# Kernel optimization log

Hardware: AMD Instinct MI355X
Metric: run time of the kernel (lower is better)

Reference implementation:

```python
import math
import jax, jax.numpy as jnp
from jax import lax

D_MODEL = 1024
BATCH = 8
SEQ = 8192
DEPTH = 2
DEC_BATCH = 16
DEC_SEQ = 2048

GRID_W = 64
Q_BLOCK = 128
HEAD_DIM = 64
EPS = 1e-6

HY_WIDTH = 512
HY_ORDER = 2
SHORT_K = 3
FILT_EMB = 33
FILT_ORDER = 64
FILT_INNER = 2
HY_FAST_DECAY = 0.3
HY_SLOW_DECAY = 1.5
HY_TARGET = 1e-2
HY_SHIFT = 0.0

GQA_HEADS = 8
GQA_KV_HEADS = 2
ROPE_THETA = 10000.0

DIFF_HEADS = 4
REL_BUCKETS = 32
REL_MAX_DIST = 128

N_BRANCH = 3
COL_SIZES = (
    (HY_ORDER + 1) * HY_WIDTH,
    HY_WIDTH,
    GQA_HEADS * HEAD_DIM,
    GQA_KV_HEADS * HEAD_DIM,
    GQA_KV_HEADS * HEAD_DIM,
    GQA_HEADS * HEAD_DIM,
    DIFF_HEADS * 2 * HEAD_DIM,
    DIFF_HEADS * 2 * HEAD_DIM,
    DIFF_HEADS * 2 * HEAD_DIM,
    DIFF_HEADS * 2 * HEAD_DIM,
)
IN_COLS = sum(COL_SIZES)
GQA_WIDTH = GQA_HEADS * HEAD_DIM
DIFF_WIDTH = DIFF_HEADS * 2 * HEAD_DIM


def rms_norm(x, g):
    xf = x.astype(jnp.float32)
    y = xf * lax.rsqrt(jnp.mean(xf * xf, axis=-1, keepdims=True) + EPS)
    return (y * g.astype(jnp.float32)).astype(x.dtype)


def split_columns(u):
    parts, start = [], 0
    for size in COL_SIZES:
        parts.append(u[..., start:start + size])
        start += size
    return parts


def axial_rope_tables(L):
    rows = L // GRID_W
    row = jnp.broadcast_to(jnp.arange(rows, dtype=jnp.float32)[:, None], (rows, GRID_W)).reshape(L)
    col = jnp.broadcast_to(jnp.arange(GRID_W, dtype=jnp.float32)[None, :], (rows, GRID_W)).reshape(L)
    n_freq = HEAD_DIM // 4
    inv_freq = ROPE_THETA ** (-jnp.arange(n_freq, dtype=jnp.float32) / n_freq)
    ang = jnp.concatenate([row[:, None] * inv_freq, col[:, None] * inv_freq], axis=-1)
    return jnp.cos(ang), jnp.sin(ang)


def apply_rope(x, cos, sin):
    half = x.shape[-1] // 2
    x1, x2 = x[..., :half], x[..., half:]
    c, s = cos[None, :, None, :], sin[None, :, None, :]
    return jnp.concatenate([x1 * c - x2 * s, x2 * c + x1 * s], axis=-1).astype(x.dtype)


def t5_bucket(rel):
    nb = REL_BUCKETS // 2
    max_exact = nb // 2
    ret = (rel > 0).astype(jnp.int32) * nb
    n = jnp.abs(rel)
    nf = jnp.maximum(n, 1).astype(jnp.float32)
    large = max_exact + (jnp.log(nf / max_exact) / math.log(REL_MAX_DIST / max_exact)
                         * (nb - max_exact)).astype(jnp.int32)
    large = jnp.minimum(large, nb - 1)
    return ret + jnp.where(n < max_exact, n, large)


def hyena_positions(L):
    t01 = jnp.linspace(0.0, 1.0, L, dtype=jnp.float32)[:, None]
    bands = (FILT_EMB - 1) // 2
    w = 2.0 * math.pi * jnp.arange(L, dtype=jnp.float32)[:, None] / L
    f = jnp.linspace(1e-4, bands - 1, bands, dtype=jnp.float32)[None, :]
    z = jnp.concatenate([t01, jnp.cos(f * w), -jnp.sin(f * w)], axis=-1)
    max_decay = math.log(HY_TARGET) / HY_FAST_DECAY
    min_decay = math.log(HY_TARGET) / HY_SLOW_DECAY
    deltas = jnp.linspace(min_decay, max_decay, HY_WIDTH, dtype=jnp.float32)
    window = jnp.exp(-t01 * jnp.abs(deltas)[None, :]) + HY_SHIFT
    return z, window


def centred_short_conv(u, w, b):
    L = u.shape[1]
    pad = SHORT_K // 2
    up = jnp.pad(u, ((0, 0), (pad, pad), (0, 0)))
    out = up[:, 0:L] * w[0]
    for j in range(1, SHORT_K):
        out = out + up[:, j:j + L] * w[j]
    return out + b


def hyena_filter(z, window, w1, b1, w2, b2, wout, freq):
    a = jnp.sin(freq * (z @ w1 + b1))
    for i in range(FILT_INNER):
        a = jnp.sin(freq * (a @ w2[i] + b2[i]))
    hf = (a @ wout).reshape(-1, 2, HY_WIDTH) * window[:, None, :]
    fwd, bwd = hf[:, 0], hf[:, 1]
    return jnp.concatenate([fwd, jnp.zeros_like(fwd[:1]), bwd[:0:-1]], axis=0).astype(jnp.float32)


def bidir_fftconv(u, c):
    L = u.shape[1]
    uf = jnp.fft.rfft(u.astype(jnp.float32), n=2 * L, axis=1)
    cf = jnp.fft.rfft(c, n=2 * L, axis=0)
    y = jnp.fft.irfft(uf * cf[None], n=2 * L, axis=1)[:, :L]
    return y.astype(u.dtype)


def gqa_attention(q, k, v):
    B, L, H, D = q.shape
    G = H // GQA_KV_HEADS
    nb = L // Q_BLOCK
    qb = q.reshape(B, nb, Q_BLOCK, GQA_KV_HEADS, G, D).transpose(1, 0, 2, 3, 4, 5)
    scale = D ** -0.5

    def block(qi):
        s = jnp.einsum('bqkgd,bskd->bkgqs', qi, k).astype(jnp.float32) * scale
        p = jax.nn.softmax(s, axis=-1).astype(v.dtype)
        return jnp.einsum('bkgqs,bskd->bqkgd', p, v)

    o = lax.map(block, qb)
    return o.transpose(1, 0, 2, 3, 4, 5).reshape(B, L, H * D)


def diff_attention(q, k, v, rel_bias, lam, lam_init, subln_g):
    B, L, H, _, D = q.shape
    nb = L // Q_BLOCK
    qb = q.reshape(B, nb, Q_BLOCK, H, 2, D).transpose(1, 0, 2, 3, 4, 5)
    starts = jnp.arange(nb, dtype=jnp.int32) * Q_BLOCK
    kpos = jnp.arange(L, dtype=jnp.int32)
    scale = D ** -0.5

    def block(args):
        qi, q0 = args
        qpos = q0 + jnp.arange(Q_BLOCK, dtype=jnp.int32)
        bucket = t5_bucket(kpos[None, :] - qpos[:, None])
        bias = jnp.take(rel_bias, bucket, axis=0).transpose(2, 0, 1).astype(jnp.float32)
        s = jnp.einsum('bqhcd,bshcd->bhcqs', qi, k).astype(jnp.float32) * scale + bias[None, :, None]
        p = jax.nn.softmax(s, axis=-1)
        a = p[:, :, 0] - lam * p[:, :, 1]
        return jnp.einsum('bhqs,bshe->bqhe', a.astype(v.dtype), v)

    o = lax.map(block, (qb, starts))
    o = o.transpose(1, 0, 2, 3, 4).reshape(B, L, H, 2 * D)
    o = rms_norm(o, subln_g) * (1.0 - lam_init)
    return o.reshape(B, L, H * 2 * D)


def mixer_layer(x, l, p, rope_cos, rope_sin, z, window, rel_bias):
    B, L, _ = x.shape
    h = rms_norm(x, p['norm_g'][l])
    u = h @ p['w_in'][l]
    (hy_u, hy_gate, gq_q, gq_k, gq_v, gq_gate, df_q, df_k, df_v, df_gate) = split_columns(u)

    hy = centred_short_conv(hy_u, p['hy_conv_w'][l], p['hy_conv_b'][l])
    x0, x1, hv = hy[..., :HY_WIDTH], hy[..., HY_WIDTH:2 * HY_WIDTH], hy[..., 2 * HY_WIDTH:]
    filt = hyena_filter(z, window, p['hy_f_w1'][l], p['hy_f_b1'][l], p['hy_f_w2'][l],
                        p['hy_f_b2'][l], p['hy_f_wout'][l], p['hy_f_freq'][l])
    hv = hv * x1
    hv = bidir_fftconv(hv, filt) + hv * p['hy_bias'][l]
    y_hy = (hv * x0) * jax.nn.silu(hy_gate)

    q = gq_q.reshape(B, L, GQA_HEADS, HEAD_DIM)
    k = gq_k.reshape(B, L, GQA_KV_HEADS, HEAD_DIM)
    v = gq_v.reshape(B, L, GQA_KV_HEADS, HEAD_DIM)
    q = apply_rope(rms_norm(q, p['q_norm_g'][l]), rope_cos, rope_sin)
    k = apply_rope(rms_norm(k, p['k_norm_g'][l]), rope_cos, rope_sin)
    y_gq = gqa_attention(q, k, v) * jax.nn.silu(gq_gate)

    dq = df_q.reshape(B, L, DIFF_HEADS, 2, HEAD_DIM)
    dk = df_k.reshape(B, L, DIFF_HEADS, 2, HEAD_DIM)
    dv = df_v.reshape(B, L, DIFF_HEADS, 2 * HEAD_DIM)
    lam_init = 0.8 - 0.6 * math.exp(-0.3 * l)
    lam = (jnp.exp(jnp.sum(p['lam_q1'][l].astype(jnp.float32) * p['lam_k1'][l].astype(jnp.float32)))
           - jnp.exp(jnp.sum(p['lam_q2'][l].astype(jnp.float32) * p['lam_k2'][l].astype(jnp.float32)))
           + lam_init)
    y_df = diff_attention(dq, dk, dv, rel_bias, lam, lam_init, p['diff_subln_g'][l]) * jax.nn.silu(df_gate)

    gates = jax.nn.sigmoid((h @ p['w_merge'][l] + p['b_merge'][l]).astype(jnp.float32))
    gates = gates.reshape(B, L, N_BRANCH, D_MODEL).astype(x.dtype)
    merged = (gates[:, :, 0] * (y_hy @ p['w_branch_hy'][l])
              + gates[:, :, 1] * (y_gq @ p['w_branch_gqa'][l])
              + gates[:, :, 2] * (y_df @ p['w_branch_diff'][l]))
    return merged @ p['w_out'][l]


def encoder_trunk(x, p, rel_bias, final_g):
    L = x.shape[1]
    rope_cos, rope_sin = axial_rope_tables(L)
    z, window = hyena_positions(L)
    for l in range(DEPTH):
        x = x + mixer_layer(x, l, p, rope_cos, rope_sin, z, window, rel_bias)
    return rms_norm(x, final_g)


def setup_inputs(seed: int = 0) -> dict:
    key = jax.random.key(seed)
    ks = iter(list(jax.random.split(key, 40)))

    def nrm(shape, scale):
        return jax.random.normal(next(ks), shape, jnp.float32) * scale

    def gain(shape, base=1.0):
        return base + 0.02 * jax.random.normal(next(ks), shape, jnp.float32)

    d = {}
    d['x_prompt'] = nrm((BATCH, SEQ, D_MODEL), 1.0)
    d['x_sample'] = nrm((DEC_BATCH, DEC_SEQ, D_MODEL), 1.0)
    d['rel_bias'] = nrm((REL_BUCKETS, DIFF_HEADS), 0.5)
    d['norm_g'] = gain((DEPTH, D_MODEL))
    d['w_in'] = nrm((DEPTH, D_MODEL, IN_COLS), D_MODEL ** -0.5)
    d['hy_conv_w'] = nrm((DEPTH, SHORT_K, (HY_ORDER + 1) * HY_WIDTH), SHORT_K ** -0.5)
    d['hy_conv_b'] = nrm((DEPTH, (HY_ORDER + 1) * HY_WIDTH), 0.02)
    d['hy_f_w1'] = nrm((DEPTH, FILT_EMB, FILT_ORDER), FILT_EMB ** -0.5)
    d['hy_f_b1'] = nrm((DEPTH, FILT_ORDER), 0.1)
    d['hy_f_w2'] = nrm((DEPTH, FILT_INNER, FILT_ORDER, FILT_ORDER), FILT_ORDER ** -0.5)
    d['hy_f_b2'] = nrm((DEPTH, FILT_INNER, FILT_ORDER), 0.1)
    d['hy_f_wout'] = nrm((DEPTH, FILT_ORDER, 2 * HY_WIDTH), 0.05 * FILT_ORDER ** -0.5)
    d['hy_f_freq'] = gain((DEPTH, FILT_ORDER))
    d['hy_bias'] = nrm((DEPTH, HY_WIDTH), 1.0)
    d['q_norm_g'] = gain((DEPTH, HEAD_DIM))
    d['k_norm_g'] = gain((DEPTH, HEAD_DIM))
    d['lam_q1'] = nrm((DEPTH, HEAD_DIM), 0.1)
    d['lam_k1'] = nrm((DEPTH, HEAD_DIM), 0.1)
    d['lam_q2'] = nrm((DEPTH, HEAD_DIM), 0.1)
    d['lam_k2'] = nrm((DEPTH, HEAD_DIM), 0.1)
    d['diff_subln_g'] = gain((DEPTH, 2 * HEAD_DIM))
    d['w_branch_hy'] = nrm((DEPTH, HY_WIDTH, D_MODEL), HY_WIDTH ** -0.5)
    d['w_branch_gqa'] = nrm((DEPTH, GQA_WIDTH, D_MODEL), GQA_WIDTH ** -0.5)
    d['w_branch_diff'] = nrm((DEPTH, DIFF_WIDTH, D_MODEL), DIFF_WIDTH ** -0.5)
    d['w_merge'] = nrm((DEPTH, D_MODEL, N_BRANCH * D_MODEL), D_MODEL ** -0.5)
    d['b_merge'] = nrm((DEPTH, N_BRANCH * D_MODEL), 0.02)
    d['w_out'] = nrm((DEPTH, D_MODEL, D_MODEL), D_MODEL ** -0.5)
    d['final_g'] = gain((D_MODEL,))
    return d


def reference(x_prompt, x_sample, rel_bias, norm_g, w_in, hy_conv_w, hy_conv_b, hy_f_w1, hy_f_b1,
              hy_f_w2, hy_f_b2, hy_f_wout, hy_f_freq, hy_bias, q_norm_g, k_norm_g, lam_q1, lam_k1,
              lam_q2, lam_k2, diff_subln_g, w_branch_hy, w_branch_gqa, w_branch_diff, w_merge, b_merge,
              w_out, final_g):
    p = dict(norm_g=norm_g, w_in=w_in, hy_conv_w=hy_conv_w, hy_conv_b=hy_conv_b, hy_f_w1=hy_f_w1,
# ... rest of the reference not shown
```

## Files before the change

### kernel.hip

```cpp
#include <hip/hip_runtime.h>
#include <hip/hip_cooperative_groups.h>
#include <cstdio>
#include <cstdint>
namespace cg = cooperative_groups;
__device__ __forceinline__ int ltid() { int t = (int)threadIdx.x; asm volatile("" : "+v"(t)); return t; }
__device__ __forceinline__ int lbid() { int b = (int)blockIdx.x; asm volatile("" : "+s"(b)); return b; }
namespace pg8 {
#define PG8_LAS __attribute__((address_space(3)))
typedef unsigned short bf16_t;
typedef short bf16x8 __attribute__((ext_vector_type(8)));
typedef float f32x4 __attribute__((ext_vector_type(4)));
typedef unsigned u32x4 __attribute__((ext_vector_type(4)));
constexpr int BM = 256, BK = 64, HALF = 128, HTB = HALF * BK * 2  , STAGE_BYTES = 8 * HTB, NXCD = 8, WGM = 8;

__host__ __device__ __forceinline__ int lds_byte(int r, int c) { const int st = (r >> 4) * 2 + (c >> 5), rr = r & 15, cc = c & 31, ob = rr * 64 + cc * 2; return st * 1024 + (ob ^ (((ob >> 9) & 1) << 5)); }
__host__ __device__ __forceinline__ void stage_rc(int b, int& R, int& C) { const int st = b / 1024, sb = b % 1024, swz = sb ^ (((sb >> 9) & 1) << 5); R = (st >> 1) * 16 + swz / 64; C = (st & 1) * 32 + (swz % 64) / 2; }
__host__ __device__ __forceinline__ int perm32(int rho) { const int n = rho >> 4, i = rho & 15; return 8 * (i >> 2) + 4 * n + (i & 3); }

struct Unit { int pm, pn; };
struct Gemm { const bf16_t* A; const bf16_t* Bt; int M, N, K; };

struct StaticOrder {
    int nM, nN, nwg, G, c;
    __host__ __device__ void init(int M, int N, int G_, int c_) { nM = M / BM; nN = N / BM; nwg = nM * nN; G = G_; c = c_; }
// ... 559 lines not shown
#pragma unroll 4
        for (int t = 0; t < 16; ++t) {
            const bf16* rt = r0 + (size_t)t * UP; const bool last = (pos0 + t + 1 >= ck.L);
#pragma unroll
            for (int ar = 0; ar < 3; ++ar) nv[ar] = last ? 0u : *(const unsigned*)(rt + UP + ar * 512);
            const unsigned gw = *(const unsigned*)(rt + C_HG);
            float o[3][2];
#pragma unroll
            for (int ar = 0; ar < 3; ++ar) { o[ar][0] = w[ar][0][0] * bflo(pv[ar]) + w[ar][1][0] * bflo(cv[ar]) + w[ar][2][0] * bflo(nv[ar]) + bb[ar][0];
                o[ar][1] = w[ar][0][1] * bfhi(pv[ar]) + w[ar][1][1] * bfhi(cv[ar]) + w[ar][2][1] * bfhi(nv[ar]) + bb[ar][1]; pv[ar] = cv[ar]; cv[ar] = nv[ar]; }
            th[lane * 17 + t] = (f32x2){o[2][0] * o[1][0], o[2][1] * o[1][1]};
            tp[lane * 17 + t] = (f32x2){o[0][0] * silu(bflo(gw)), o[0][1] * silu(bfhi(gw))};
        }
        asm volatile("s_waitcnt lgkmcnt(0)" ::: "memory");
#pragma unroll 4
        for (int i = 0; i < 16; ++i) { const int pl = 4 * i + (lane >> 4), tt = lane & 15; const size_t o = (size_t)(cbk * 64 + pl) * CH + t0 + tt;
            HVP[o] = th[pl * 17 + tt]; PMP[o] = tp[pl * 17 + tt]; }
        asm volatile("s_waitcnt lgkmcnt(0)" ::: "memory");
    }
}
typedef short bf16x8 __attribute__((ext_vector_type(8)));
typedef short s16x4 __attribute__((ext_vector_type(4)));
typedef float f32x16 __attribute__((ext_vector_type(16)));
typedef float f32x2_t __attribute__((ext_vector_type(2)));
typedef __bf16 bf16x2_t __attribute__((ext_vector_type(2)));
__device__ __forceinline__ unsigned cvtpk(float lo, float hi) { f32x2_t v = {lo, hi}; bf16x2_t b = __builtin_convertvector(v, bf16x2_t); return __builtin_bit_cast(unsigned, b); }
__device__ __forceinline__ int crow(int r, int hi) { return (r & 3) + 8 * (r >> 2) + 4 * hi; }
__device__ __forceinline__ s16x4 vtr(const LAS unsigned char* p) { return __builtin_bit_cast(s16x4, __builtin_amdgcn_ds_read_tr16_b64_v4i16((LAS s16x4*)p)); }
constexpr int ATT_K = 0;
constexpr int ATT_TB_DIFF = 4 * 8192 + 4 * 16384;
constexpr float C1 = 0.125f * LOG2E;
__device__ __forceinline__ void glds16(const void* gsrc, unsigned lds_dst) { unsigned keep;
    asm volatile("s_mov_b32 %0, m0\n\ts_mov_b32 m0, %2\n\ts_nop 0\n\tglobal_load_lds_dwordx4 %1, off\n\ts_mov_b32 m0, %0" : "=&s"(keep) : "v"(gsrc), "s"(lds_dst) : "memory"); }

template <int VD, bool BIAS, bool OMAX, int G>
__device__ __forceinline__ void flash_pass(LAS unsigned char* lds, const bf16* Qrow, const bf16* Kg, const bf16* Vg, int L, int qpos, int qw0, float bl, float br, f32x16 (&o)[VD / 32], float& l_out) {
    const int tid = ltid(), lane = tid & 63, r32 = lane & 31, hi = lane >> 5;
    constexpr int VROW = VD * 2, VT = 64 * VROW, NVL = VD / 64, NSL = 2 * G, ATT_V = NSL * 8192, ATT_TB = ATT_V + NSL * VT;
    const LAS float* tb = (const LAS float*)(lds + ATT_TB);
    typedef const __attribute__((address_space(1))) u32x4* g4p;
    const int wv = __builtin_amdgcn_readfirstlane(tid >> 6); const int ldsa = (int)(unsigned)(uintptr_t)lds;
    const bf16* ksrc; { const int X = wv * 1024 + lane * 16, line = X >> 8, c16 = ((X >> 4) & 15) ^ (line & 15), key = 2 * line + (c16 >> 3), ch = c16 & 7; ksrc = Kg + (size_t)key * UP + ch * 8; }
    const bf16* vsrc[NVL];
#pragma unroll
    for (int i = 0; i < NVL; ++i) { const int X = i * 8192 + wv * 1024 + lane * 16; const int key = (VD == 64) ? (X >> 7) : (X >> 8), posb = (VD == 64) ? (X & 127) : (X & 255);
        const int swz = (VD == 64) ? (((key >> 1) & 1) << 6) : ((key & 3) << 6); vsrc[i] = Vg + (size_t)key * UP + ((posb ^ swz) >> 1); }
#define ATT_DMA(tt_, sl_) do { const size_t go_ = (size_t)(tt_) * 64 * UP; \
        glds16(ksrc + go_, (unsigned)__builtin_amdgcn_readfirstlane(ldsa + ATT_K + (sl_) * 8192 + wv * 1024)); \
        _Pragma("unroll") for (int i_ = 0; i_ < NVL; ++i_) glds16(vsrc[i_] + go_, (unsigned)__builtin_amdgcn_readfirstlane(ldsa + ATT_V + (sl_) * VT + i_ * 8192 + wv * 1024)); } while (0)
#define ATT_DMAGROUP(g_) do { _Pragma("unroll") for (int j_ = 0; j_ < G; ++j_) { const int tt_ = (g_) * G + j_; ATT_DMA(tt_, tt_ & (NSL - 1)); } } while (0)
#define ATT_BAR() do { __builtin_amdgcn_s_barrier(); asm volatile("" ::: "memory"); } while (0)
    int koff[2][4];
#pragma unroll
    for (int kb = 0; kb < 2; ++kb)
#pragma unroll
        for (int s = 0; s < 4; ++s) { const int key = 32 * kb + r32, line = key >> 1, c16 = ((key & 1) << 3) | (2 * s + hi); koff[kb][s] = line * 256 + ((c16 ^ (line & 15)) << 4); }
    const int q4 = (lane & 15) >> 2, p4 = lane & 3, g1 = (lane >> 4) & 1;
    const int vsw = (VD == 64) ? ((q4 >> 1) & 1) : q4;
    const int vbase = (4 * hi + q4) * VROW + 32 * g1 + 8 * p4;
    bf16x8 qf[4];
#pragma unroll
    for (int s = 0; s < 4; ++s) qf[s] = __builtin_bit_cast(bf16x8, *(g4p)(Qrow + 16 * s + 8 * hi));
    float m_run = OMAX ? -1e30f : 0.f, l_run = 0.f;
    const int nt = L >> 6;
    asm volatile("" :: "v"(qf[0]), "v"(qf[1]), "v"(qf[2]), "v"(qf[3]) : "memory");
    asm volatile("s_waitcnt vmcnt(0)" ::: "memory");
    const int ng = nt / G;
    ATT_DMAGROUP(0); if (ng > 1) ATT_DMAGROUP(1);
    if (ng > 1) { if (G * (1 + NVL) == 8) asm volatile("s_waitcnt vmcnt(8)" ::: "memory"); else asm volatile("s_waitcnt vmcnt(6)" ::: "memory"); } else asm volatile("s_waitcnt vmcnt(0)" ::: "memory");
    static_assert(G * (1 + NVL) == 8 || G * (1 + NVL) == 6, "vmcnt immediates above");
    ATT_BAR();
#pragma unroll 1
    for (int t = 0; t < nt; ++t) {
        const int cur = t & (NSL - 1);
        const LAS unsigned char* kbuf = lds + ATT_K + cur * 8192; const LAS unsigned char* vbuf = lds + ATT_V + cur * VT;
        f32x16 p[2];
        { bf16x8 kf[2][4];
#pragma unroll
          for (int kb = 0; kb < 2; ++kb)
#pragma unroll
            for (int s = 0; s < 4; ++s) kf[kb][s] = *(const LAS bf16x8*)(kbuf + koff[kb][s]);
          __builtin_amdgcn_sched_barrier(0);
#pragma unroll
          for (int kb = 0; kb < 2; ++kb) { f32x16 acc;
#pragma unroll
            for (int r = 0; r < 16; ++r) acc[r] = 0.f;
#pragma unroll
            for (int s = 0; s < 4; ++s) acc = __builtin_amdgcn_mfma_f32_32x32x16_bf16(kf[kb][s], qf[s], acc, 0, 0, 0);
            p[kb] = acc; } }
        s16x4 vlo[2][4], vhi[2][4];
#define VREAD(buf_, db_) do { const int cofs_ = (((db_) ^ vsw) << 6); _Pragma("unroll") for (int kb = 0; kb < 2; ++kb) _Pragma("unroll") for (int ss = 0; ss < 2; ++ss) { \
            const LAS unsigned char* vp_ = vbuf + vbase + (32 * kb + 16 * ss) * VROW + cofs_; vlo[buf_][2 * kb + ss] = vtr(vp_); vhi[buf_][2 * kb + ss] = vtr(vp_ + 8 * VROW); } } while (0)
        VREAD(0, 0);
        __builtin_amdgcn_sched_barrier(0);
        const int k0 = t * 64; float mulc, bconst, mx = -3e38f; bool nearT = false;
        if (BIAS) { const int rlo = k0 - qw0 - 31, rhi = k0 + 63 - qw0; nearT = !(rhi <= -128 || rlo >= 128); }
        if (BIAS && nearT) {
#pragma unroll
            for (int kb = 0; kb < 2; ++kb)
#pragma unroll
                for (int r4 = 0; r4 < 4; ++r4) {
#pragma unroll
                    for (int e = 0; e < 4; ++e) { const int r = 4 * r4 + e; int rel = k0 + 32 * kb + crow(r, hi) - qpos; rel = rel < -128 ? -128 : (rel > 128 ? 128 : rel); const float v = p[kb][r] * C1 + tb[rel + 128]; p[kb][r] = v; mx = fmaxf(mx, v); }
                    __builtin_amdgcn_sched_barrier(0); }
            mulc = 1.0f; bconst = 0.f;
        } else {
            if (OMAX) {
#pragma unroll
                for (int kb = 0; kb < 2; ++kb)
#pragma unroll
                    for (int r = 0; r < 16; ++r) mx = fmaxf(mx, p[kb][r]); }
            bconst = BIAS ? (k0 < qw0 ? bl : br) : 0.f; mx = mx * C1 + bconst; mulc = C1;
        }
        if (OMAX) {
            mx = fmaxf(mx, __shfl_xor(mx, 32));
            if (__any(mx > m_run)) { const float mn = fmaxf(m_run, mx), al = __builtin_amdgcn_exp2f(m_run - mn); l_run *= al;
#pragma unroll
                for (int db = 0; db < VD / 32; ++db) o[db] *= al;
                m_run = mn; }
        }
        const f32x2 mul2 = (f32x2){mulc, mulc}, add2 = (f32x2){bconst - m_run, bconst - m_run}; f32x2 ls2 = (f32x2){0.f, 0.f};
#pragma unroll
        for (int kb = 0; kb < 2; ++kb)
#pragma unroll
            for (int r = 0; r < 16; r += 2) { f32x2 v = (f32x2){p[kb][r], p[kb][r + 1]}; v = v * mul2 + add2; f32x2 e; e.x = __builtin_amdgcn_exp2f(v.x); e.y = __builtin_amdgcn_exp2f(v.y); ls2 += e; p[kb][r] = e.x; p[kb][r + 1] = e.y; }
        l_run += ls2.x + ls2.y;
        bf16x8 pk[2][2];
#pragma unroll
        for (int kb = 0; kb < 2; ++kb)
#pragma unroll
            for (int ss = 0; ss < 2; ++ss) { u32x4 w; w.x = cvtpk(p[kb][8 * ss + 0], p[kb][8 * ss + 1]); w.y = cvtpk(p[kb][8 * ss + 2], p[kb][8 * ss + 3]); w.z = cvtpk(p[kb][8 * ss + 4], p[kb][8 * ss + 5]); w.w = cvtpk(p[kb][8 * ss + 6], p[kb][8 * ss + 7]);
                pk[kb][ss] = __builtin_bit_cast(bf16x8, w); }
        __builtin_amdgcn_sched_barrier(0);
#pragma unroll
        for (int db = 0; db < VD / 32; ++db) {
            if (db + 1 < VD / 32) { if ((db + 1) & 1) VREAD(1, db + 1); else VREAD(0, db + 1); }
#pragma unroll
            for (int kb = 0; kb < 2; ++kb)
#pragma unroll
                for (int ss = 0; ss < 2; ++ss) { const bf16x8 vf = (db & 1) ? __builtin_shufflevector(vlo[1][2 * kb + ss], vhi[1][2 * kb + ss], 0, 1, 2, 3, 4, 5, 6, 7) : __builtin_shufflevector(vlo[0][2 * kb + ss], vhi[0][2 * kb + ss], 0, 1, 2, 3, 4, 5, 6, 7);
                    o[db] = __builtin_amdgcn_mfma_f32_32x32x16_bf16(vf, pk[kb][ss], o[db], 0, 0, 0); }
            __builtin_amdgcn_sched_barrier(0); }
#undef VREAD
        if (((t + 1) & (G - 1)) == 0) {
            asm volatile("s_waitcnt vmcnt(0)" ::: "memory"); ATT_BAR();
            const int g2 = (t + 1) / G + 1; if (g2 < ng) ATT_DMAGROUP(g2); }
    }
#undef ATT_DMA
#undef ATT_DMAGROUP
#undef ATT_BAR
    l_out = l_run + __shfl_xor(l_run, 32);
}
__device__ __forceinline__ void gqa_unit(const AV& a, LAS unsigned char* lds, int seqrow0, int L, int h, int qb) {
    const int tid = ltid(), lane = tid & 63, wave = tid >> 6, r32 = lane & 31, hi = lane >> 5;
    const bf16* U = (const bf16*)(AWS + WS_U); bf16* Y = (bf16*)(AWS + WS_Y) + (size_t)1 * CH * 512;
    const int qw0 = qb * 256 + wave * 32, qpos = qw0 + r32; const size_t row = (size_t)(seqrow0 + qpos);
    f32x16 o[2];
#pragma unroll
    for (int db = 0; db < 2; ++db)
#pragma unroll
        for (int r = 0; r < 16; ++r) o[db][r] = 0.f;
    float l;
    flash_pass<64, false, false, 4>(lds, U + row * UP + C_GQ + 64 * h, U + (size_t)seqrow0 * UP + C_GK + 64 * (h >> 2), U + (size_t)seqrow0 * UP + C_GV + 64 * (h >> 2), L, qpos, qw0, 0.f, 0.f, o, l);
    const float inv = 1.0f / l;
#pragma unroll
    for (int db = 0; db < 2; ++db)
#pragma unroll
        for (int g = 0; g < 4; ++g) { const int d = 32 * db + 8 * g + 4 * hi; const u32x2 gw = *(const u32x2*)(U + row * UP + C_GG + 64 * h + d);
            const float y0 = o[db][4 * g] * inv * silu(bflo(gw.x)), y1 = o[db][4 * g + 1] * inv * silu(bfhi(gw.x)), y2 = o[db][4 * g + 2] * inv * silu(bflo(gw.y)), y3 = o[db][4 * g + 3] * inv * silu(bfhi(gw.y));
            u32x2 w; w.x = cvtpk(y0, y1); w.y = cvtpk(y2, y3); *(u32x2*)(Y + row * 512 + 64 * h + d) = w; }
}
__device__ __forceinline__ void diff_unit(const AV& a, LAS unsigned char* lds, int seqrow0, int L, int h, int qb, int layer) {
    const int tid = ltid(), lane = tid & 63, wave = tid >> 6, r32 = lane & 31, hi = lane >> 5;
    const bf16* U = (const bf16*)(AWS + WS_U); bf16* Y = (bf16*)(AWS + WS_Y) + (size_t)2 * CH * 512; float* DT = (float*)(AWS + WS_DT);
    const float* relb = AIN(I_RELB);
    LAS float* tb = (LAS float*)(lds + ATT_TB_DIFF);
    for (int i = tid; i < 257; i += NT) { const int rel = i - 128, n = rel < 0 ? -rel : rel; int b = rel > 0 ? 16 : 0;
        if (n < 8) b += n; else { const int v = 8 + (31 - __builtin_clz((unsigned)(n * n))) - 6; b += v < 15 ? v : 15; }
        tb[i] = relb[b * 4 + h] * LOG2E; }
    const float bl = relb[15 * 4 + h] * LOG2E, br = relb[31 * 4 + h] * LOG2E;
    const float li = 0.8f - 0.6f * __expf(-0.3f * (float)layer);
    float d1, d2; { const float q1 = AIN(I_LQ1)[layer * 64 + lane], k1 = AIN(I_LK1)[layer * 64 + lane], q2 = AIN(I_LQ2)[layer * 64 + lane], k2 = AIN(I_LK2)[layer * 64 + lane]; d1 = wave_sum(q1 * k1); d2 = wave_sum(q2 * k2); }
    const float lam = __expf(d1) - __expf(d2) + li;
    const int qw0 = qb * 256 + wave * 32, qpos = qw0 + r32; const size_t row = (size_t)(seqrow0 + qpos);
    __syncthreads();
    f32x16 o[4]; float l; float ss = 0.f;
#pragma unroll 1
    for (int c = 0; c < 2; ++c) {
#pragma unroll
        for (int db = 0; db < 4; ++db)
#pragma unroll
            for (int r = 0; r < 16; ++r) o[db][r] = 0.f;
        flash_pass<128, true, true, 2>(lds, U + row * UP + C_DQ + 128 * h + 64 * c, U + (size_t)seqrow0 * UP + C_DK + 128 * h + 64 * c, U + (size_t)seqrow0 * UP + C_DV + 128 * h, L, qpos, qw0, bl, br, o, l);
        if (c == 0) { const float inv = 1.0f / l;
#pragma unroll
            for (int db = 0; db < 4; ++db)
#pragma unroll
                for (int g = 0; g < 4; ++g) { const int d = 32 * db + 8 * g + 4 * hi; *(f32x4*)(DT + row * 512 + 128 * h + d) = (f32x4){o[db][4 * g] * inv, o[db][4 * g + 1] * inv, o[db][4 * g + 2] * inv, o[db][4 * g + 3] * inv}; }
        } else { const float inv = lam / l;
#pragma unroll
            for (int db = 0; db < 4; ++db)
#pragma unroll
                for (int g = 0; g < 4; ++g) { const int d = 32 * db + 8 * g + 4 * hi; const f32x4 o0 = *(const f32x4*)(DT + row * 512 + 128 * h + d);
#pragma unroll
                    for (int e = 0; e < 4; ++e) { const float v = o0[e] - o[db][4 * g + e] * inv; o[db][4 * g + e] = v; ss += v * v; } }
        }
    }
    ss += __shfl_xor(ss, 32);
    const float rs = (1.0f / sqrtf(ss * (1.0f / 128.0f) + EPS)) * (1.0f - li);
    const float* sg = AIN(I_SUBLN) + layer * 128;
#pragma unroll
    for (int db = 0; db < 4; ++db)
#pragma unroll
        for (int g = 0; g < 4; ++g) { const int d = 32 * db + 8 * g + 4 * hi; const u32x2 gw = *(const u32x2*)(U + row * UP + C_DG + 128 * h + d); const f32x4 gn = *(const f32x4*)(sg + d);
            const float y0 = o[db][4 * g] * rs * gn.x * silu(bflo(gw.x)), y1 = o[db][4 * g + 1] * rs * gn.y * silu(bfhi(gw.x)), y2 = o[db][4 * g + 2] * rs * gn.z * silu(bflo(gw.y)), y3 = o[db][4 * g + 3] * rs * gn.w * silu(bfhi(gw.y));
            u32x2 w; w.x = cvtpk(y0, y1); w.y = cvtpk(y2, y3); *(u32x2*)(Y + row * 512 + 128 * h + d) = w; }
}
template <int LOG4, int BATCH> __device__ __forceinline__ void hyena_unit(const AV& a, LAS unsigned char* lds, int seqrow0, int pr0, int layer) {
    constexpr int N = 1 << (2 * LOG4), L = N / 2, NPAD = N + N / 16;
    const int tid = ltid(); LAS f32x2* buf = (LAS f32x2*)lds;
    bf16* Y = (bf16*)(AWS + WS_Y) + (size_t)seqrow0 * 512;
    const unsigned char* sp = AWS + WS_SPEC + layer * SPEC_LAYER;
    constexpr int SPS = (LOG4 == 7) ? SPS_P : SPS_S;
    const f32x2* Pg = ((LOG4 == 7) ? (const f32x2*)sp : (const f32x2*)(sp + 2 * SPEC_P_BYTES)) + (size_t)pr0 * SPS;
    const f32x2* Mg = ((LOG4 == 7) ? (const f32x2*)(sp + SPEC_P_BYTES) : (const f32x2*)(sp + 2 * SPEC_P_BYTES + SPEC_S_BYTES)) + (size_t)pr0 * SPS;
    const f32x2* hvp = (const f32x2*)(AWS + WS_HVP) + (size_t)pr0 * CH + seqrow0; const f32x2* pmp = (const f32x2*)(AWS + WS_PMP) + (size_t)pr0 * CH + seqrow0;
#pragma unroll
    for (int b = 0; b < BATCH; ++b)
        for (int t = tid; t < L; t += NT) { buf[b * NPAD + PADI(t)] = hvp[(size_t)b * CH + t]; buf[b * NPAD + PADI(t + L)] = (f32x2){0.f, 0.f}; }
    __syncthreads();
    const f32x2* tw = (const f32x2*)(AWS + WS_TW);
    fft_fwd<LOG4, BATCH>(buf, tw, tid);
#pragma unroll
    for (int b = 0; b < BATCH; ++b)
        for (int k = tid; k <= L; k += NT) { const int p1 = b * NPAD + PADI(digitrev<LOG4>(k)), p2 = b * NPAD + PADI(digitrev<LOG4>((N - k) & (N - 1))); const f32x2 z1 = buf[p1], z2 = buf[p2], P = Pg[(size_t)b * SPS + k], M = Mg[(size_t)b * SPS + k];
            const f32x2 y1 = cmul(z1, P) + cmul(cconj(z2), M), y2 = cmulc(z2, P) + cmulc(cconj(z1), M);
            buf[p1] = y1; if (p2 != p1) buf[p2] = y2; }
    __syncthreads();
    fft_inv<LOG4, BATCH>(buf, tw, tid);
    for (int t = tid; t < L; t += NT) { unsigned w[BATCH];
#pragma unroll
        for (int b = 0; b < BATCH; ++b) { const f32x2 y = buf[b * NPAD + PADI(t)], m = pmp[(size_t)b * CH + t]; w[b] = cvtpk(y.x * m.x, y.y * m.y); }
        if (BATCH == 4) *(u32x4*)(Y + (size_t)t * 512 + 2 * pr0) = (u32x4){w[0], w[BATCH > 1 ? 1 : 0], w[BATCH > 2 ? 2 : 0], w[BATCH > 3 ? 3 : 0]};
        else *(unsigned*)(Y + (size_t)t * 512 + 2 * pr0) = w[0]; }
    __syncthreads();
}
#define XB_TMO      128
#define XB_XCNT(j)  (256  + 64 * (j))
#define XB_XSUB(j)  (1280 + 64 * (j))
#define XB_XGEN(j)  (2304 + 64 * (j))
#define XB_TOP      3328
#define XB_TOPGEN   3392
#define XCD_BAR_WORDS 3456
#define XB_SPIN_CAP (1u << 18)

__device__ __forceinline__ unsigned xb_ld(unsigned* p)              { return __hip_atomic_load(p, __ATOMIC_RELAXED, __HIP_MEMORY_SCOPE_AGENT); }
__device__ __forceinline__ unsigned xb_add(unsigned* p, unsigned v) { return __hip_atomic_fetch_add(p, v, __ATOMIC_RELAXED, __HIP_MEMORY_SCOPE_AGENT); }
__device__ __forceinline__ unsigned xb_xcc_id() { return (unsigned)__builtin_amdgcn_s_getreg((3 << 11) | 20) & 0xFu; }
#define XB_SPIN(cond, bar) do { unsigned _sp = 0; while (cond) { __builtin_amdgcn_s_sleep(1); \
    if ((++_sp & 255u) == 0u) { if (xb_ld(&(bar)[XB_TMO])) break; if (_sp > XB_SPIN_CAP) { atomicAdd(&(bar)[XB_TMO], 1u); break; } } } } while (0)

struct XcdBarrier {
    unsigned* bar; unsigned x;
    volatile LAS unsigned* st;
};

__device__ __forceinline__ XcdBarrier xcd_barrier_post(unsigned* bar, volatile LAS unsigned* st) {
    XcdBarrier b; b.bar = bar; b.x = xb_xcc_id(); b.st = st;
    if (threadIdx.x == 0) (void)xb_add(&bar[XB_XCNT(b.x)], 1u);
    return b;
}
__device__ __forceinline__ void xcd_barrier_complete(unsigned* bar, unsigned x, unsigned& nloc, unsigned& nx) {
    const unsigned G = gridDim.x * gridDim.y * gridDim.z;
    unsigned sum, cnt, mine, sp = 0u;
    for (;;) {
        sum = 0u; cnt = 0u; mine = 0u;
#pragma unroll
        for (unsigned j = 0; j < 16; ++j) { const unsigned c = xb_ld(&bar[XB_XCNT(j)]); sum += c; cnt += (c > 0u) ? 1u : 0u; mine = (j == x) ? c : mine; }
        if (sum == G) break;
        __builtin_amdgcn_s_sleep(1);
        if ((++sp & 255u) == 0u) { if (xb_ld(&bar[XB_TMO])) break; if (sp > XB_SPIN_CAP) { atomicAdd(&bar[XB_TMO], 1u); break; } }
    }
    nloc = mine > 0u ? mine : 1u; nx = cnt > 0u ? cnt : 1u;
}

__device__ __forceinline__ void xcd_barrier(const XcdBarrier& b) {
    asm volatile("s_waitcnt vmcnt(0)" ::: "memory");
    __syncthreads();
    if (threadIdx.x == 0) {
        unsigned* bar = b.bar;
        __builtin_amdgcn_s_waitcnt(0);
        unsigned nloc = b.st[0], nx = b.st[1];
        if (nloc == 0u) { xcd_barrier_complete(bar, b.x, nloc, nx); b.st[0] = nloc; b.st[1] = nx; }
        const unsigned old = xb_add(&bar[XB_XSUB(b.x)], 1u);
        const unsigned gen = old / nloc;
        if (old + 1u == (gen + 1u) * nloc) {
            __builtin_amdgcn_fence(__ATOMIC_RELEASE, "agent");
            asm volatile("s_waitcnt vmcnt(0)" ::: "memory");
            const unsigned og = xb_add(&bar[XB_TOP], 1u);
            const unsigned tg = og / nx;
            if (og + 1u == (tg + 1u) * nx) xb_add(&bar[XB_TOPGEN], 1u);
            else XB_SPIN(xb_ld(&bar[XB_TOPGEN]) == tg, bar);
            __builtin_amdgcn_fence(__ATOMIC_ACQUIRE, "agent");
            xb_add(&bar[XB_XGEN(b.x)], 1u);
            asm volatile("s_waitcnt vmcnt(0)" ::: "memory");
        } else {
            XB_SPIN(xb_ld(&bar[XB_XGEN(b.x)]) == gen, bar);
            __builtin_amdgcn_fence(__ATOMIC_ACQUIRE, "agent");
            asm volatile("s_waitcnt vmcnt(0)" ::: "memory");
        }
    }
    __syncthreads();
}

__device__ __forceinline__ void step_mix(const AV& a, LAS unsigned char* lds, int c, int layer, unsigned* ctr, int tmask) {
    const Chunk ck = chunk_of(c); const int nqb = ck.L / 256, nD = ck.nseq * 4 * nqb, nG = ck.nseq * 8 * nqb, nF = (ck.L == LP) ? ck.nseq * 256 : ck.nseq * 64, total = nD + nG + nF;
    volatile LAS unsigned* wq = (volatile LAS unsigned*)(lds + LDS_MAIN);
    for (;;) {
        if (ltid() == 0) wq[0] = atomicAdd(ctr, 1u);
        __syncthreads();
        const int u = (int)wq[0];
        __syncthreads();
        if (u >= total) break;
        if (u < nD) { if (tmask & 1) { const int qb = u % nqb, sh = u / nqb, h = sh & 3, s = sh >> 2; diff_unit(a, lds, s * ck.L, ck.L, h, qb, layer); } }
        else if (u < nD + nG) { if (tmask & 2) { const int v = u - nD, qb = v % nqb, sh = v / nqb, h = sh & 7, s = sh >> 3; gqa_unit(a, lds, s * ck.L, ck.L, h, qb); } }
        else { if (tmask & 4) { const int v = u - nD - nG; if (ck.L == LP) hyena_unit<7, 1>(a, lds, (v >> 8) * LP, v & 255, layer); else hyena_unit<6, 4>(a, lds, (v >> 6) * LS, (v & 63) * 4, layer); } }
    }
}
constexpr int STEPS_PER = 6, NPRO = 3, NSTEPS = NPRO + NCHUNK * 2 * STEPS_PER + 1;
__global__ void __launch_bounds__(NT, 2) mega_fwd(Args kargs) {
    extern __shared__ __attribute__((aligned(16))) unsigned char lds_raw[];
    LAS unsigned char* lds = (LAS unsigned char*)lds_raw;
    cg::grid_group grid = cg::this_grid();
    kargp_t kp = (kargp_t)__builtin_amdgcn_kernarg_segment_ptr();
    { volatile LAS unsigned* misc = (volatile LAS unsigned*)(lds + LDS_MAIN + 64); if (ltid() < 16) misc[ltid()] = 0u; }
    __syncthreads();
    XcdBarrier xbar = xcd_barrier_post((unsigned*)(kargs.ws + WS_CTL) + CW_BAR, (volatile LAS unsigned*)(lds + LDS_MAIN + 64 + 32));
    const int step_lo = kargs.lo, step_hi = kargs.hi;
#pragma unroll 1
    for (int step = step_lo; step < step_hi; ++step) {
        asm volatile("" : "+s"(kp));
        AV a; a.p = kp; unsigned char* ws = AWS;
        if (step == 0) { if (EN(0)) step_pro_a(a, lds); }
        else if (step == 1) { if (EN(11)) { step_pro_a2(a, lds); if (DUP_MASK & 32) { xcd_barrier(xbar); step_pro_a2(a, lds); } } }
        else if (step == 2) { if (EN(1)) { step_pro_b(a, lds); if (DUP_MASK & 64) { xcd_barrier(xbar); step_pro_b(a, lds); } } }
        else if (step == NSTEPS - 1) { if (DUP_MASK & 256) { for (int q = 0; q < 100; ++q) xcd_barrier(xbar); } if (EN(2)) step_final(a); }
        else {
            const int s2 = step - NPRO, cl = s2 / STEPS_PER, k = s2 - cl * STEPS_PER, c = cl >> 1, layer = cl & 1;
            const Chunk ck = chunk_of(c);
            if (k == 0) { if (layer == 0) continue;
                if (EN(3)) { step_norm(a, c, layer); if (DUP_MASK & 128) { xcd_barrier(xbar); step_norm(a, c, layer); } } }
            else if (k == 2) { if (EN(5)) { step_prep(a, c, layer); step_prep_hy(a, lds, c, layer); } }
            else if (k == 3) {
#pragma unroll 1
                for (int rep = 0; rep < ((DUP_MASK & 7) ? 2 : 1); ++rep) { if (rep) xcd_barrier(xbar); step_mix(a, lds, c, layer, (unsigned*)(ws + WS_CTL) + step * 16 + 4 * rep, rep ? (DUP_MASK & 7) : 7); } }
            else { if (EN(4)) {
                pg8::Gemm g; pg8::OrderAll S; pg8::EpiAll E; const int G = (int)gridDim.x, bid = lbid();
                S.so.init(CH, k == 1 ? NCAT : 1024, G, bid); S.o2 = pg8::OrderG2{CH / 256, G, bid}; S.mode = (k == 4) ? 2 : 1;
                float* O = AOUT + (size_t)ck.tok0 * DM; const float* X = layer == 0 ? xin_rows(a, ck.tok0) : O;
                E.mode = (k == 1) ? 1 : (k == 4) ? 2 : 3;
                E.e1 = pg8::EpiG1{(pg8::bf16_t*)(ws + WS_U), (pg8::bf16_t*)(ws + WS_G), AIN(I_BMERGE) + layer * GP};
                E.e2 = pg8::EpiG2{(const pg8::bf16_t*)(ws + WS_G), (float*)(ws + WS_TMP), (pg8::bf16_t*)(ws + WS_MG), CH / 256};
                E.e3 = pg8::EpiG3{X, O};
                if (k == 1) g = pg8::Gemm{layer == 0 ? (const pg8::bf16_t*)(ws + WS_HN0) + (size_t)ck.tok0 * DM : (const pg8::bf16_t*)(ws + WS_HN), (const pg8::bf16_t*)(ws + WS_WCAT + layer * WCAT_BYTES), CH, NCAT, 1024};
                else if (k == 4) g = pg8::Gemm{(const pg8::bf16_t*)(ws + WS_Y), (const pg8::bf16_t*)(ws + WS_WBT + layer * WBT_BYTES), 3 * CH, 3072, 512};
                else g = pg8::Gemm{(const pg8::bf16_t*)(ws + WS_MG), (const pg8::bf16_t*)(ws + WS_WOT + layer * WOT_BYTES), CH, 1024, 1024};
                const int nrep = (((DUP_MASK & 8) && k == 1) || ((DUP_MASK & 16) && k == 4)) ? 2 : 1;
#pragma unroll 1
                for (int rep = 0; rep < nrep; ++rep) { if (rep) xcd_barrier(xbar); pg8::gemm_phase<pg8::EpiAll, pg8::OrderAll, true, true>(lds, g, S, E); }
            } }
        }
        if (step + 1 < step_hi) { if (step == 0) grid.sync(); else xcd_barrier(xbar); }
    }
}
#ifndef MK_MULTI
#define MK_MULTI 0
#endif
extern "C" void kernel_launch(void* const* d_in, const int* in_sizes, int n_in, void* d_out, int out_size, void* d_ws, size_t ws_size, hipStream_t stream) {
    static int grid = 0;
    if (grid == 0) {
        if (n_in != N_IN || out_size != NTOK * DM || ws_size < WS_END) { fprintf(stderr, "kernel_launch: unexpected shapes (n_in %d, out %d, ws %zu)\n", n_in, out_size, ws_size); grid = -1; return; }
        int dev = 0, cus = 0, per_cu = 0;
        hipGetDevice(&dev); hipDeviceGetAttribute(&cus, hipDeviceAttributeMultiprocessorCount, dev);
        if (hipFuncSetAttribute((const void*)mega_fwd, hipFuncAttributeMaxDynamicSharedMemorySize, LDS_BYTES) != hipSuccess) { fprintf(stderr, "kernel_launch: hipFuncSetAttribute failed\n"); grid = -1; return; }
        hipOccupancyMaxActiveBlocksPerMultiprocessor(&per_cu, (const void*)mega_fwd, NT, LDS_BYTES);
        (void)hipGetLastError();
        if (per_cu < 1) per_cu = 1;
        grid = cus * 1;
        fprintf(stderr, "kernel_launch: cus %d per_cu %d grid %d\n", cus, per_cu, grid);
    }
    if (grid < 0) return;
    hipMemsetAsync((char*)d_ws + WS_CTL, 0, CTL_BYTES, stream);
    Args a{};
    for (int i = 0; i < N_IN; ++i) a.in[i] = (const float*)d_in[i];
    a.out = (float*)d_out; a.ws = (unsigned char*)d_ws;
#if MK_MULTI
    for (int s = 0; s < NSTEPS; ++s) { a.lo = s; a.hi = s + 1; hipLaunchKernelGGL(mega_fwd, dim3(grid), dim3(NT), LDS_BYTES, stream, a); }
#else
    a.lo = 0; a.hi = NSTEPS;
    void* args[] = {&a};
    hipError_t e = hipLaunchCooperativeKernel((const void*)mega_fwd, dim3(grid), dim3(NT), args, LDS_BYTES, stream);
    if (e != hipSuccess) fprintf(stderr, "cooperative launch failed: %s (grid %d)\n", hipGetErrorString(e), grid);
#endif
}
```

Before: 16.83 ms.

## Process two 32-row query tiles per wave in GQA attention unit

The GQA attention unit now covers 512 query rows per work unit instead of 256, with each wave handling 64 queries as two 32-row tiles. Each K/V tile staged into LDS is reused by both query tiles, which halves the K/V traffic and LDS reads per query. The flash_pass call is replaced by an inlined loop with its own DMA grouping and swizzled layouts. The cost is higher register pressure (doubled accumulators and Q fragments) and half as many GQA units, which reduces load-balancing granularity in the work queue.

Result: no change. 16.50 ms (-1.9%).

```diff
diff --git a/kernel.hip b/kernel.hip
--- a/kernel.hip
+++ b/kernel.hip
@@ -735,23 +735,106 @@
     l_out = l_run + __shfl_xor(l_run, 32);
 }
 __device__ __forceinline__ void gqa_unit(const AV& a, LAS unsigned char* lds, int seqrow0, int L, int h, int qb) {
-    const int tid = ltid(), lane = tid & 63, wave = tid >> 6, r32 = lane & 31, hi = lane >> 5;
+    const int tid = ltid(), lane = tid & 63, r32 = lane & 31, hi = lane >> 5;
     const bf16* U = (const bf16*)(AWS + WS_U); bf16* Y = (bf16*)(AWS + WS_Y) + (size_t)1 * CH * 512;
-    const int qw0 = qb * 256 + wave * 32, qpos = qw0 + r32; const size_t row = (size_t)(seqrow0 + qpos);
-    f32x16 o[2];
-#pragma unroll
-    for (int db = 0; db < 2; ++db)
-#pragma unroll
-        for (int r = 0; r < 16; ++r) o[db][r] = 0.f;
-    float l;
-    flash_pass<64, false, false, 4>(lds, U + row * UP + C_GQ + 64 * h, U + (size_t)seqrow0 * UP + C_GK + 64 * (h >> 2), U + (size_t)seqrow0 * UP + C_GV + 64 * (h >> 2), L, qpos, qw0, 0.f, 0.f, o, l);
-    const float inv = 1.0f / l;
-#pragma unroll
-    for (int db = 0; db < 2; ++db)
-#pragma unroll
-        for (int g = 0; g < 4; ++g) { const int d = 32 * db + 8 * g + 4 * hi; const u32x2 gw = *(const u32x2*)(U + row * UP + C_GG + 64 * h + d);
-            const float y0 = o[db][4 * g] * inv * silu(bflo(gw.x)), y1 = o[db][4 * g + 1] * inv * silu(bfhi(gw.x)), y2 = o[db][4 * g + 2] * inv * silu(bflo(gw.y)), y3 = o[db][4 * g + 3] * inv * silu(bfhi(gw.y));
-            u32x2 w; w.x = cvtpk(y0, y1); w.y = cvtpk(y2, y3); *(u32x2*)(Y + row * 512 + 64 * h + d) = w; }
+    constexpr int G = 4, NSL = 2 * G, VROW = 128, VT = 8192, ATT_V = NSL * 8192;
+    typedef const __attribute__((address_space(1))) u32x4* g4p;
+    const int wv = __builtin_amdgcn_readfirstlane(tid >> 6); const int ldsa = (int)(unsigned)(uintptr_t)lds;
+    const int qw0 = qb * 512 + wv * 64;
+    const bf16* Kg = U + (size_t)seqrow0 * UP + C_GK + 64 * (h >> 2); const bf16* Vg = U + (size_t)seqrow0 * UP + C_GV + 64 * (h >> 2);
+    const bf16* ksrc; { const int X = wv * 1024 + lane * 16, line = X >> 8, c16 = ((X >> 4) & 15) ^ (line & 15), key = 2 * line + (c16 >> 3), ch = c16 & 7; ksrc = Kg + (size_t)key * UP + ch * 8; }
+    const bf16* vsrc; { const int X = wv * 1024 + lane * 16, key = X >> 7, posb = X & 127, swz = ((key >> 1) & 1) << 6; vsrc = Vg + (size_t)key * UP + ((posb ^ swz) >> 1); }
+#define GQ_DMA(tt_, sl_) do { const size_t go_ = (size_t)(tt_) * 64 * UP; \
+        glds16(ksrc + go_, (unsigned)__builtin_amdgcn_readfirstlane(ldsa + ATT_K + (sl_) * 8192 + wv * 1024)); \
+        glds16(vsrc + go_, (unsigned)__builtin_amdgcn_readfirstlane(ldsa + ATT_V + (sl_) * VT + wv * 1024)); } while (0)
+#define GQ_DMAGROUP(g_) do { _Pragma("unroll") for (int j_ = 0; j_ < G; ++j_) { const int tt_ = (g_) * G + j_; GQ_DMA(tt_, tt_ & (NSL - 1)); } } while (0)
+#define GQ_BAR() do { __builtin_amdgcn_s_barrier(); asm volatile("" ::: "memory"); } while (0)
+    int koff[2][4];
+#pragma unroll
+    for (int kb = 0; kb < 2; ++kb)
+#pragma unroll
+        for (int s = 0; s < 4; ++s) { const int key = 32 * kb + r32, line = key >> 1, c16 = ((key & 1) << 3) | (2 * s + hi); koff[kb][s] = line * 256 + ((c16 ^ (line & 15)) << 4); }
+    const int q4 = (lane & 15) >> 2, p4 = lane & 3, g1 = (lane >> 4) & 1;
+    const int vsw = (q4 >> 1) & 1;
+    const int vbase = (4 * hi + q4) * VROW + 32 * g1 + 8 * p4;
+    bf16x8 qf[2][4];
+#pragma unroll
+    for (int j = 0; j < 2; ++j)
+#pragma unroll
+        for (int s = 0; s < 4; ++s) qf[j][s] = __builtin_bit_cast(bf16x8, *(g4p)(U + (size_t)(seqrow0 + qw0 + 32 * j + r32) * UP + C_GQ + 64 * h + 16 * s + 8 * hi));
+    f32x16 o[2][2];
+#pragma unroll
+    for (int j = 0; j < 2; ++j)
+#pragma unroll
+        for (int db = 0; db < 2; ++db)
+#pragma unroll
+            for (int r = 0; r < 16; ++r) o[j][db][r] = 0.f;
+    float lrun[2] = {0.f, 0.f};
+    const int nt = L >> 6, ng = nt / G;
+    asm volatile("" :: "v"(qf[0][0]), "v"(qf[0][1]), "v"(qf[0][2]), "v"(qf[0][3]), "v"(qf[1][0]), "v"(qf[1][1]), "v"(qf[1][2]), "v"(qf[1][3]) : "memory");
+    asm volatile("s_waitcnt vmcnt(0)" ::: "memory");
+    GQ_DMAGROUP(0); if (ng > 1) GQ_DMAGROUP(1);
+    if (ng > 1) asm volatile("s_waitcnt vmcnt(8)" ::: "memory"); else asm volatile("s_waitcnt vmcnt(0)" ::: "memory");
+    GQ_BAR();
+#pragma unroll 1
+    for (int t = 0; t < nt; ++t) {
+        const int cur = t & (NSL - 1);
+        const LAS unsigned char* kbuf = lds + ATT_K + cur * 8192; const LAS unsigned char* vbuf = lds + ATT_V + cur * VT;
+        f32x16 p[2][2];
+        { bf16x8 kf[2][4];
+#pragma unroll
+          for (int kb = 0; kb < 2; ++kb)
+#pragma unroll
+            for (int s = 0; s < 4; ++s) kf[kb][s] = *(const LAS bf16x8*)(kbuf + koff[kb][s]);
+          __builtin_amdgcn_sched_barrier(0);
+#pragma unroll
+          for (int kb = 0; kb < 2; ++kb)
+#pragma unroll
+            for (int j = 0; j < 2; ++j) { f32x16 acc;
+#pragma unroll
+              for (int r = 0; r < 16; ++r) acc[r] = 0.f;
+#pragma unroll
+              for (int s = 0; s < 4; ++s) acc = __builtin_amdgcn_mfma_f32_32x32x16_bf16(kf[kb][s], qf[j][s], acc, 0, 0, 0);
+              p[j][kb] = acc; } }
+        s16x4 vlo[2][4], vhi[2][4];
+#define GQ_VREAD(buf_, db_) do { const int cofs_ = (((db_) ^ vsw) << 6); _Pragma("unroll") for (int kb = 0; kb < 2; ++kb) _Pragma("unroll") for (int ss = 0; ss < 2; ++ss) { \
+            const LAS unsigned char* vp_ = vbuf + vbase + (32 * kb + 16 * ss) * VROW + cofs_; vlo[buf_][2 * kb + ss] = vtr(vp_); vhi[buf_][2 * kb + ss] = vtr(vp_ + 8 * VROW); } } while (0)
+        bf16x8 pk[2][2][2];
+#pragma unroll
+        for (int j = 0; j < 2; ++j) { float ls0 = 0.f, ls1 = 0.f;
+#pragma unroll
+            for (int kb = 0; kb < 2; ++kb) {
+#pragma unroll
+                for (int r = 0; r < 16; r += 2) { const float e0 = __builtin_amdgcn_exp2f(p[j][kb][r] * C1), e1 = __builtin_amdgcn_exp2f(p[j][kb][r + 1] * C1); ls0 += e0; ls1 += e1; p[j][kb][r] = e0; p[j][kb][r + 1] = e1; }
+#pragma unroll
+                for (int ss = 0; ss < 2; ++ss) { u32x4 w; w.x = cvtpk(p[j][kb][8 * ss + 0], p[j][kb][8 * ss + 1]); w.y = cvtpk(p[j][kb][8 * ss + 2], p[j][kb][8 * ss + 3]); w.z = cvtpk(p[j][kb][8 * ss + 4], p[j][kb][8 * ss + 5]); w.w = cvtpk(p[j][kb][8 * ss + 6], p[j][kb][8 * ss + 7]);
+                    pk[j][kb][ss] = __builtin_bit_cast(bf16x8, w); } }
+            lrun[j] += ls0 + ls1; }
+        __builtin_amdgcn_sched_barrier(0);
+        GQ_VREAD(0, 0); GQ_VREAD(1, 1);
+#pragma unroll
+        for (int db = 0; db < 2; ++db) {
+#pragma unroll
+            for (int kb = 0; kb < 2; ++kb)
+#pragma unroll
+                for (int ss = 0; ss < 2; ++ss) { const bf16x8 vf = db ? __builtin_shufflevector(vlo[1][2 * kb + ss], vhi[1][2 * kb + ss], 0, 1, 2, 3, 4, 5, 6, 7) : __builtin_shufflevector(vlo[0][2 * kb + ss], vhi[0][2 * kb + ss], 0, 1, 2, 3, 4, 5, 6, 7);
+#pragma unroll
+                    for (int j = 0; j < 2; ++j) o[j][db] = __builtin_amdgcn_mfma_f32_32x32x16_bf16(vf, pk[j][kb][ss], o[j][db], 0, 0, 0); }
+            __builtin_amdgcn_sched_barrier(0); }
+#undef GQ_VREAD
+        if (((t + 1) & (G - 1)) == 0) { asm volatile("s_waitcnt vmcnt(0)" ::: "memory"); GQ_BAR(); const int g2 = (t + 1) / G + 1; if (g2 < ng) GQ_DMAGROUP(g2); }
+    }
+#undef GQ_DMA
+#undef GQ_DMAGROUP
+#undef GQ_BAR
+#pragma unroll
+    for (int j = 0; j < 2; ++j) { const float l = lrun[j] + __shfl_xor(lrun[j], 32); const float inv = 1.0f / l; const size_t row = (size_t)(seqrow0 + qw0 + 32 * j + r32);
+#pragma unroll
+        for (int db = 0; db < 2; ++db)
+#pragma unroll
+            for (int g = 0; g < 4; ++g) { const int d = 32 * db + 8 * g + 4 * hi; const u32x2 gw = *(const u32x2*)(U + row * UP + C_GG + 64 * h + d);
+                const float y0 = o[j][db][4 * g] * inv * silu(bflo(gw.x)), y1 = o[j][db][4 * g + 1] * inv * silu(bfhi(gw.x)), y2 = o[j][db][4 * g + 2] * inv * silu(bflo(gw.y)), y3 = o[j][db][4 * g + 3] * inv * silu(bfhi(gw.y));
+                u32x2 w; w.x = cvtpk(y0, y1); w.y = cvtpk(y2, y3); *(u32x2*)(Y + row * 512 + 64 * h + d) = w; } }
 }
 __device__ __forceinline__ void diff_unit(const AV& a, LAS unsigned char* lds, int seqrow0, int L, int h, int qb, int layer) {
     const int tid = ltid(), lane = tid & 63, wave = tid >> 6, r32 = lane & 31, hi = lane >> 5;
@@ -897,7 +980,7 @@
 }
 
 __device__ __forceinline__ void step_mix(const AV& a, LAS unsigned char* lds, int c, int layer, unsigned* ctr, int tmask) {
-    const Chunk ck = chunk_of(c); const int nqb = ck.L / 256, nD = ck.nseq * 4 * nqb, nG = ck.nseq * 8 * nqb, nF = (ck.L == LP) ? ck.nseq * 256 : ck.nseq * 64, total = nD + nG + nF;
+    const Chunk ck = chunk_of(c); const int nqb = ck.L / 256, nqg = ck.L / 512, nD = ck.nseq * 4 * nqb, nG = ck.nseq * 8 * nqg, nF = (ck.L == LP) ? ck.nseq * 256 : ck.nseq * 64, total = nD + nG + nF;
     volatile LAS unsigned* wq = (volatile LAS unsigned*)(lds + LDS_MAIN);
     for (;;) {
         if (ltid() == 0) wq[0] = atomicAdd(ctr, 1u);
@@ -906,7 +989,7 @@
         __syncthreads();
         if (u >= total) break;
         if (u < nD) { if (tmask & 1) { const int qb = u % nqb, sh = u / nqb, h = sh & 3, s = sh >> 2; diff_unit(a, lds, s * ck.L, ck.L, h, qb, layer); } }
-        else if (u < nD + nG) { if (tmask & 2) { const int v = u - nD, qb = v % nqb, sh = v / nqb, h = sh & 7, s = sh >> 3; gqa_unit(a, lds, s * ck.L, ck.L, h, qb); } }
+        else if (u < nD + nG) { if (tmask & 2) { const int v = u - nD, qb = v % nqg, sh = v / nqg, h = sh & 7, s = sh >> 3; gqa_unit(a, lds, s * ck.L, ck.L, h, qb); } }
         else { if (tmask & 4) { const int v = u - nD - nG; if (ck.L == LP) hyena_unit<7, 1>(a, lds, (v >> 8) * LP, v & 255, layer); else hyena_unit<6, 4>(a, lds, (v >> 6) * LS, (v & 63) * 4, layer); } }
     }
 }
```
